# Performance work log

Hardware: AMD Instinct MI355X
Metric: run time of the kernel (lower is better)

## Reference

```python
"""One post-norm (DeepNorm) hybrid decoder layer with two parallel causal token mixers.

Inputs : x (BATCH, SEQ, D_MODEL) float32 residual stream (the LayerNorm output of the previous layer),
         stacked per-layer parameters with a leading DEPTH axis.
Output : (BATCH, SEQ, D_MODEL).

Per layer:
  proj = x @ w_in   (single combined projection, columns partitioned among
                     [q | k | v | attn SiLU gate | conv h | conv B | conv C | conv SiLU gate | merge gate logits])
  mixer A (short gated conv): yA = (B * causal_dwconv3(C * h)) * silu(gate_A) @ w_conv_out
  mixer B (dilated sliding-window attention, NoPE): 3 head groups with (window, dilation) in
          (128,1),(512,4),(2048,16); query t attends keys t, t-d, ..., t-window; group outputs per
          head slot combined with weights = softmax over groups of the row log-sum-exp (softmax denominators);
          yB = o * silu(gate_B) @ w_att_out
  merge : z = sigmoid(gA) * yA + sigmoid(gB) * yB ; out = z @ w_o
  norm  : x <- LayerNorm(alpha * x + out), alpha = (2*DEPTH)^(1/4)
"""
import jax, jax.numpy as jnp
from jax import lax
import numpy as np

D_MODEL = 1024
BATCH = 1
SEQ = 16384
DEPTH = 1

HEAD_DIM = 64
HEADS_PER_GROUP = D_MODEL // 128
ATT_GROUPS = ((128, 1), (512, 4), (2048, 16))
N_GROUPS = 3
ATT_QKV_WIDTH = N_GROUPS * HEADS_PER_GROUP * HEAD_DIM
ATT_OUT_WIDTH = HEADS_PER_GROUP * HEAD_DIM
CONV_WIDTH = D_MODEL
CONV_K = 3
DN_ALPHA = (2.0 * DEPTH) ** 0.25
DN_BETA = (8.0 * DEPTH) ** -0.25
LN_EPS = 1e-5
SECTION_WIDTHS = (ATT_QKV_WIDTH, ATT_QKV_WIDTH, ATT_QKV_WIDTH, ATT_OUT_WIDTH,
                  CONV_WIDTH, CONV_WIDTH, CONV_WIDTH, CONV_WIDTH, 2 * D_MODEL)
IN_WIDTH = 4 * ATT_QKV_WIDTH // 4 * 3 + ATT_OUT_WIDTH + 4 * CONV_WIDTH + 2 * D_MODEL
V_START = 2 * ATT_QKV_WIDTH
V_END = 3 * ATT_QKV_WIDTH


def layer_norm(x, g, b):
    xf = x.astype(jnp.float32)
    mu = jnp.mean(xf, axis=-1, keepdims=True)
    var = jnp.mean(jnp.square(xf - mu), axis=-1, keepdims=True)
    y = (xf - mu) * lax.rsqrt(var + LN_EPS) * g.astype(jnp.float32) + b.astype(jnp.float32)
    return y.astype(x.dtype)


def causal_short_conv(u, w):
    s = u.shape[1]
    up = jnp.pad(u, ((0, 0), (CONV_K - 1, 0), (0, 0)))
    y = w[0] * up[:, 0:s]
    for j in range(1, CONV_K):
        y = y + w[j] * up[:, j:j + s]
    return y


def dilated_window_attention(q, k, v, window, dilation):
    """q, k, v: [B, S, H, Dh]. Query t attends keys t - j*dilation, j = 0..window//dilation.
    Returns out [B, S, H, Dh] (float32) and row log-sum-exp [B, S, H] (float32)."""
    b, s, h, dh = q.shape
    n_win = window // dilation
    blk = n_win
    length = s // dilation
    n_blk = -(-length // blk)
    pad = n_blk * blk - length

    def to_blocks(t):
        t = t.reshape(b, length, dilation, h, dh).transpose(0, 2, 1, 3, 4)
        t = jnp.pad(t, ((0, 0), (0, 0), (0, pad), (0, 0), (0, 0)))
        return t.reshape(b, dilation, n_blk, blk, h, dh)

    def with_prev(t):
        prev = jnp.pad(t, ((0, 0), (0, 0), (1, 0), (0, 0), (0, 0), (0, 0)))[:, :, :-1]
        return jnp.concatenate([prev, t], axis=3)

    qb = to_blocks(q)
    kc = with_prev(to_blocks(k))
    vc = with_prev(to_blocks(v))

    scores = jnp.einsum('brnqhd,brnkhd->brnhqk', qb, kc,
                        preferred_element_type=jnp.float32) * (dh ** -0.5)
    q_idx = jnp.arange(blk)[:, None]
    k_idx = jnp.arange(2 * blk)[None, :] - blk
    rel = q_idx - k_idx
    blk_start = (jnp.arange(n_blk) * blk)[:, None, None]
    valid = (rel >= 0) & (rel <= n_win) & (blk_start + k_idx >= 0)
    scores = jnp.where(valid[:, None], scores, -jnp.inf)
    lse = jax.nn.logsumexp(scores, axis=-1)
    probs = jnp.exp(scores - lse[..., None])
    out = jnp.einsum('brnhqk,brnkhd->brnqhd', probs, vc.astype(jnp.float32))

    def from_blocks(t):
        rest = t.shape[4:]
        t = t.reshape((b, dilation, n_blk * blk) + rest)[:, :, :length]
        return jnp.swapaxes(t, 1, 2).reshape((b, s) + rest)

    return from_blocks(out), from_blocks(lse.transpose(0, 1, 2, 4, 3))


def hybrid_layer(x, w_in, conv_w, w_conv_out, w_att_out, b_gate, w_o, ln_g, ln_b):
    b, s, _ = x.shape
    proj = jnp.einsum('bsd,de->bse', x, w_in)
    idx = np.cumsum(SECTION_WIDTHS)[:-1]
    q, k, v, g_att, h_c, b_c, c_c, g_conv, gate_logits = jnp.split(proj, idx, axis=-1)

    q = q.reshape(b, s, N_GROUPS, HEADS_PER_GROUP, HEAD_DIM)
    k = k.reshape(b, s, N_GROUPS, HEADS_PER_GROUP, HEAD_DIM)
    v = v.reshape(b, s, N_GROUPS, HEADS_PER_GROUP, HEAD_DIM)
    outs, lses = [], []
    for gi, (window, dilation) in enumerate(ATT_GROUPS):
        o, l = dilated_window_attention(q[:, :, gi], k[:, :, gi], v[:, :, gi], window, dilation)
        outs.append(o)
        lses.append(l)
    outs = jnp.stack(outs)
    mix = jax.nn.softmax(jnp.stack(lses), axis=0)
    att = jnp.sum(mix[..., None] * outs, axis=0).reshape(b, s, ATT_OUT_WIDTH).astype(x.dtype)
    y_att = jnp.einsum('bse,ed->bsd', att * jax.nn.silu(g_att), w_att_out)

    conv = causal_short_conv(c_c * h_c, conv_w)
    y_conv = jnp.einsum('bse,ed->bsd', (b_c * conv) * jax.nn.silu(g_conv), w_conv_out)

    gates = jax.nn.sigmoid(gate_logits + b_gate)
    g_c, g_a = jnp.split(gates, 2, axis=-1)
    merged = g_c * y_conv + g_a * y_att
    out = jnp.einsum('bsd,de->bse', merged, w_o)

    return layer_norm(DN_ALPHA * x + out, ln_g, ln_b)


def setup_inputs(seed: int = 0) -> dict:
    key = jax.random.key(seed)
    ks = jax.random.split(key, 10)
    x = jax.random.normal(ks[0], (BATCH, SEQ, D_MODEL), jnp.float32)
    w_in = jax.random.normal(ks[1], (DEPTH, D_MODEL, IN_WIDTH), jnp.float32) * D_MODEL ** -0.5
    w_in = w_in.at[:, :, V_START:V_END].multiply(DN_BETA)
    conv_w = jax.random.normal(ks[2], (DEPTH, CONV_K, CONV_WIDTH), jnp.float32) * CONV_K ** -0.5
    w_conv_out = jax.random.normal(ks[3], (DEPTH, CONV_WIDTH, D_MODEL), jnp.float32) * (CONV_WIDTH ** -0.5 * DN_BETA)
    w_att_out = jax.random.normal(ks[4], (DEPTH, ATT_OUT_WIDTH, D_MODEL), jnp.float32) * (ATT_OUT_WIDTH ** -0.5 * DN_BETA)
    b_gate = jax.random.normal(ks[5], (DEPTH, 2 * D_MODEL), jnp.float32) * 0.1
    w_o = jax.random.normal(ks[6], (DEPTH, D_MODEL, D_MODEL), jnp.float32) * (D_MODEL ** -0.5 * DN_BETA)
    ln_g = 1.0 + 0.02 * jax.random.normal(ks[7], (DEPTH, D_MODEL), jnp.float32)
    ln_b = 0.02 * jax.random.normal(ks[8], (DEPTH, D_MODEL), jnp.float32)
    return {"x": x, "w_in": w_in, "conv_w": conv_w, "w_conv_out": w_conv_out,
            "w_att_out": w_att_out, "b_gate": b_gate, "w_o": w_o, "ln_g": ln_g, "ln_b": ln_b}


def reference(x, w_in, conv_w, w_conv_out, w_att_out, b_gate, w_o, ln_g, ln_b):
    h = x
    for layer in range(DEPTH):
        h = hybrid_layer(h, w_in[layer], conv_w[layer], w_conv_out[layer], w_att_out[layer],
                         b_gate[layer], w_o[layer], ln_g[layer], ln_b[layer])
    return h
```

## Files before the change

### kernel.hip

```cpp
#include <hip/hip_runtime.h>
#include <hip/hip_cooperative_groups.h>
#include <cstdio>
#include <cstdint>
namespace cg = cooperative_groups;

#ifndef N_LAUNCH_MODE
#define N_LAUNCH_MODE 1
#endif

#define LAS __attribute__((address_space(3)))
#define GAS __attribute__((address_space(1)))
typedef unsigned short bf16_t;
typedef short bf16x8 __attribute__((ext_vector_type(8)));
typedef float f32x4 __attribute__((ext_vector_type(4)));
typedef float f32x2 __attribute__((ext_vector_type(2)));
typedef float f32x16 __attribute__((ext_vector_type(16)));
typedef unsigned u32x4 __attribute__((ext_vector_type(4)));
typedef unsigned u32x2 __attribute__((ext_vector_type(2)));
typedef __bf16 bf16x2_t __attribute__((ext_vector_type(2)));

constexpr int S = 16384, D = 1024, NIN = 11264, QKVW = 1536, AW = 512;
constexpr float LN_EPS = 1e-5f;
constexpr float DN_ALPHA = 1.189207115002721f;
constexpr float C2 = 0.125f * 1.4426950408889634f;
constexpr int NPH = 8;

constexpr size_t MiB = 1u << 20;
constexpr size_t WS_XB = 0;
constexpr size_t WS_WIN = 32 * MiB;
constexpr size_t WS_WY = 54 * MiB;
constexpr size_t WS_WO = 57 * MiB;
constexpr size_t WS_QK = 59 * MiB;
constexpr size_t WS_VT = 155 * MiB;
constexpr size_t WS_OG = 203 * MiB;
constexpr size_t WS_LSE = 251 * MiB;
constexpr size_t WS_END = 253 * MiB;
constexpr size_t WS_SG = WS_QK, WS_RATIO = WS_QK + 16 * MiB, WS_GA = WS_QK + 48 * MiB, WS_A2 = WS_VT, WS_MERGED = WS_XB;

__device__ __forceinline__ unsigned cvt_pk(float lo, float hi) { f32x2 v = {lo, hi}; bf16x2_t b = __builtin_convertvector(v, bf16x2_t); return __builtin_bit_cast(unsigned, b); }
__device__ __forceinline__ float bf_lo(unsigned w) { return __uint_as_float(w << 16); }
__device__ __forceinline__ float bf_hi(unsigned w) { return __uint_as_float(w & 0xffff0000u); }
__device__ __forceinline__ float sigmoidf_(float x) { return __builtin_amdgcn_rcpf(1.0f + __expf(-x)); }
__device__ __forceinline__ float siluf_(float x) { return x * sigmoidf_(x); }

namespace pg8 {
constexpr int BM = 256, BK = 64, HALF = 128, HTB = HALF * BK * 2, STAGE_BYTES = 8 * HTB, NXCD = 8, WGM = 8;
__host__ __device__ __forceinline__ int lds_byte(int r, int c) { const int st = (r >> 4) * 2 + (c >> 5), rr = r & 15, cc = c & 31, ob = rr * 64 + cc * 2; return st * 1024 + (ob ^ (((ob >> 9) & 1) << 5)); }
__host__ __device__ __forceinline__ void stage_rc(int b, int& R, int& C) { const int st = b / 1024, sb = b % 1024, swz = sb ^ (((sb >> 9) & 1) << 5); R = (st >> 1) * 16 + swz / 64; C = (st & 1) * 32 + (swz % 64) / 2; }
__host__ __device__ __forceinline__ int perm32(int rho) { const int n = rho >> 4, i = rho & 15; return 8 * (i >> 2) + 4 * n + (i & 3); }

struct Unit { int type, pm, pn; };

struct Order {
    int nM, nN, nwg, G, c;
    __device__ void init(int nM_, int nN_, int G_, int c_) { nM = nM_; nN = nN_; nwg = nM * nN; G = G_; c = c_; }
    __device__ bool raw(int i, int& pm, int& pn) const {
        const long L = (long)i * G + c; if (L >= nwg) return false;
        int wgid = (int)L; { const int q = nwg / NXCD, r = nwg % NXCD, xcd = wgid % NXCD, off = wgid / NXCD; wgid = (xcd < r ? xcd * (q + 1) : r * (q + 1) + (xcd - r) * q) + off; }
        const int nig = WGM * nN, gid = wgid / nig, fm = gid * WGM, gsz = (nM - fm) < WGM ? (nM - fm) : WGM;
        pm = fm + ((wgid % nig) % gsz); pn = (wgid % nig) / gsz; return true;
    }
};

template <class Epi, class Sched>
__device__ __forceinline__ void gemm_phase(LAS unsigned char* lds, const int K, const Sched& S, const Epi& E) {
    const int tid = threadIdx.x, wid = __builtin_amdgcn_readfirstlane(tid >> 6), lane = tid & 63, wr = wid >> 2, wc = wid & 3, fr = lane & 15, fq = lane >> 4;
    const int nt = K / BK;
    unsigned voffA[2], vbR[2], vbC[2];
#pragma unroll
    for (int i = 0; i < 2; ++i) { int R, C; stage_rc(tid * 16 + i * 8192, R, C); const int Rb = Epi::PERM ? ((R & ~31) + perm32(R & 31)) : R;
        voffA[i] = (unsigned)(R * K + C) * 2u; vbR[i] = (unsigned)(Rb * K) * 2u; vbC[i] = (unsigned)C * 2u; }
    const size_t kstep = (size_t)(BK * 2);
    const size_t hstep = (size_t)HALF * K * 2;
    const unsigned ldsw = (unsigned)wid * 1024u;
    const int aoff = lds_byte(wr * 64 + fr, fq * 8), boff = lds_byte(wc * 32 + fr, fq * 8);
#define PG8_SA(b, h) (((b) * 2 + (h)) * HTB)
#define PG8_SB(b, h) ((4 + (b) * 2 + (h)) * HTB)
#define PG8_STAGE(bufoff, gbase, voff) do { _Pragma("unroll") for (int _i = 0; _i < 2; ++_i) \
        __builtin_amdgcn_global_load_lds((const unsigned*)((const char*)(gbase) + (voff)[_i]), (LAS unsigned*)(lds + (bufoff) + ldsw + _i * 8192), 16, 0, 0); } while (0)
#define PG8_LDA(dst, b, h) do { _Pragma("unroll") for (int m = 0; m < 4; ++m) _Pragma("unroll") for (int k = 0; k < 2; ++k) dst[m][k] = *(const LAS bf16x8*)(lds + PG8_SA(b, h) + aoff + m * 2048 + k * 1024); } while (0)
#define PG8_LDB(dst, b, h) do { _Pragma("unroll") for (int n = 0; n < 2; ++n) _Pragma("unroll") for (int k = 0; k < 2; ++k) dst[n][k] = *(const LAS bf16x8*)(lds + PG8_SB(b, h) + boff + n * 2048 + k * 1024); } while (0)
#define PG8_MMA(ai, bj, At, Bt) do { __builtin_amdgcn_s_setprio(1); _Pragma("unroll") for (int m = 0; m < 4; ++m) _Pragma("unroll") for (int n = 0; n < 2; ++n) _Pragma("unroll") for (int k = 0; k < 2; ++k) \
        acc[ai][bj][m][n] = __builtin_amdgcn_mfma_f32_16x16x32_bf16(Bt[n][k], At[m][k], acc[ai][bj][m][n], 0, 0, 0); __builtin_amdgcn_s_setprio(0); } while (0)
#define PG8_WAIT_V(n) asm volatile("s_waitcnt vmcnt(" #n ")" ::: "memory")
#define PG8_WAIT_L(n) asm volatile("s_waitcnt lgkmcnt(" #n ")" ::: "memory")
#define PG8_BAR __builtin_amdgcn_s_barrier()
#define PG8_SCHED __builtin_amdgcn_sched_barrier(0)
    Unit cur, nxt; int ui = 0;
    if (!S.next(0, cur)) return;
    f32x4 acc[2][2][4][2];
#pragma unroll
    for (int a = 0; a < 2; ++a)
#pragma unroll
        for (int b = 0; b < 2; ++b)
#pragma unroll
            for (int m = 0; m < 4; ++m)
#pragma unroll
                for (int n = 0; n < 2; ++n) acc[a][b][m][n] = (f32x4){0.f, 0.f, 0.f, 0.f};
    bf16x8 At[4][2], B0[2][2], B1[2][2];
    const char* cA; const char* cB; int cd;
    S.locate(cur, cA, cB, cd);
    size_t hstepB = hstep * (size_t)cd;
    {
    unsigned voffB[2] = {vbR[0] * (unsigned)cd + vbC[0], vbR[1] * (unsigned)cd + vbC[1]};
    PG8_STAGE(PG8_SB(0, 0), cB, voffB); PG8_STAGE(PG8_SB(0, 1), cB + hstepB, voffB); PG8_STAGE(PG8_SA(0, 0), cA, voffA); PG8_STAGE(PG8_SA(0, 1), cA + hstep, voffA);
    if (wr == 1) PG8_BAR;
    PG8_WAIT_V(2); PG8_BAR;
    PG8_STAGE(PG8_SB(1, 0), cB + kstep, voffB); PG8_STAGE(PG8_SA(1, 0), cA + kstep, voffA); PG8_STAGE(PG8_SB(1, 1), cB + hstepB + kstep, voffB);
    PG8_WAIT_V(6); PG8_BAR;
    }
    for (;;) {
        const bool has_next = S.next(ui + 1, nxt);
        const char* nA = cA; const char* nB = cB; int nd = cd;
        if (has_next) S.locate(nxt, nA, nB, nd);
        const size_t nhstepB = hstep * (size_t)nd;
        for (int t = 0; t < nt; t += 2) {
            const bool last = (t == nt - 2);
            if constexpr (Epi::HOOK_T >= 0) { if (t == Epi::HOOK_T) { int t2 = threadIdx.x; asm volatile("" : "+v"(t2)); E.hook(acc, cur, (t2 >> 8) & 1, (t2 >> 6) & 3, t2 & 15, (t2 >> 4) & 3); } }
            const char* a1 = cA + (size_t)(t + 1) * kstep;
            const char* a2 = last ? nA : cA + (size_t)(t + 2) * kstep; const char* b2 = last ? nB : cB + (size_t)(t + 2) * kstep;
            const char* a3 = a2 + kstep; const char* b3 = b2 + kstep;
            const unsigned dsel = (unsigned)(last ? nd : cd);
            unsigned vB2[2] = {vbR[0] * dsel + vbC[0], vbR[1] * dsel + vbC[1]};
            const size_t hB2 = last ? nhstepB : hstepB;
            PG8_LDB(B0, 0, 0); PG8_LDB(B1, 0, 1); PG8_SCHED; PG8_LDA(At, 0, 0); PG8_STAGE(PG8_SA(1, 1), a1 + hstep, voffA);
            PG8_WAIT_V(8); PG8_WAIT_L(0); PG8_BAR; PG8_MMA(0, 0, At, B0); PG8_MMA(0, 1, At, B1); PG8_BAR; PG8_SCHED;
            PG8_LDA(At, 0, 1); PG8_STAGE(PG8_SB(0, 0), b2, vB2); PG8_STAGE(PG8_SB(0, 1), b2 + hB2, vB2); PG8_STAGE(PG8_SA(0, 0), a2, voffA);
            PG8_WAIT_V(8); PG8_WAIT_L(0); PG8_BAR; PG8_MMA(1, 0, At, B0); PG8_MMA(1, 1, At, B1); PG8_BAR; PG8_SCHED;
            PG8_LDB(B0, 1, 0); PG8_LDB(B1, 1, 1); PG8_SCHED; PG8_LDA(At, 1, 0); PG8_STAGE(PG8_SA(0, 1), a2 + hstep, voffA);
            PG8_WAIT_V(8); PG8_WAIT_L(0); PG8_BAR; PG8_MMA(0, 0, At, B0); PG8_MMA(0, 1, At, B1); PG8_BAR; PG8_SCHED;
            PG8_LDA(At, 1, 1); PG8_STAGE(PG8_SB(1, 0), b3, vB2); PG8_STAGE(PG8_SB(1, 1), b3 + hB2, vB2); PG8_STAGE(PG8_SA(1, 0), a3, voffA);
            PG8_WAIT_V(8); PG8_WAIT_L(0); PG8_BAR; PG8_MMA(1, 0, At, B0); PG8_MMA(1, 1, At, B1); PG8_BAR; PG8_SCHED;
        }
        if (wr == 0) PG8_BAR;
        { int t2 = threadIdx.x; asm volatile("" : "+v"(t2)); E(acc, cur, (t2 >> 8) & 1, (t2 >> 6) & 3, t2 & 15, (t2 >> 4) & 3); }
        if (!has_next) break;
#pragma unroll
        for (int a = 0; a < 2; ++a)
#pragma unroll
            for (int b = 0; b < 2; ++b)
#pragma unroll
                for (int m = 0; m < 4; ++m)
#pragma unroll
                    for (int n = 0; n < 2; ++n) acc[a][b][m][n] = (f32x4){0.f, 0.f, 0.f, 0.f};
        cur = nxt; cA = nA; cB = nB; cd = nd; hstepB = nhstepB; ++ui;
        if (wr == 1) PG8_BAR;
    }
    PG8_WAIT_V(0);
    PG8_BAR;
#undef PG8_SA
#undef PG8_SB
#undef PG8_STAGE
#undef PG8_LDA
#undef PG8_LDB
#undef PG8_MMA
#undef PG8_WAIT_V
#undef PG8_WAIT_L
#undef PG8_BAR
#undef PG8_SCHED
}
}
using pg8::Unit;

__device__ __forceinline__ u32x4 pack8(const f32x4 a, const f32x4 b) { u32x4 w; w.x = cvt_pk(a[0], a[1]); w.y = cvt_pk(a[2], a[3]); w.z = cvt_pk(b[0], b[1]); w.w = cvt_pk(b[2], b[3]); return w; }

struct SchedIn {
    pg8::Order o; int part; const char* XB; const char* WIN;
    __device__ __forceinline__ bool next(int i, Unit& u) const {
        int pm, vn; if (!o.raw(i, pm, vn)) return false;
        if (part == 0) {
            if (vn < 12) { u.type = 0; u.pm = pm; u.pn = vn; }
            else if (vn < 26) { u.type = 0; u.pm = pm; u.pn = vn + 8; }
            else { u.type = 1; u.pm = vn - 26; u.pn = pm; }
        } else {
            u.type = 0; u.pm = pm; u.pn = vn < 2 ? 34 + vn : (vn < 4 ? 16 + vn : 32 + vn);
        }
        return true;
    }
    __device__ __forceinline__ void locate(const Unit& u, const char*& A, const char*& B, int& dB) const {
        if (u.type == 0) { A = XB + (size_t)u.pm * 256 * D * 2; B = WIN + (size_t)u.pn * 256 * D * 2; dB = 1; }
        else { const int g = u.pm >> 1, dsh = 2 * g, b0 = u.pn * 256, r = b0 >> (14 - dsh), l0 = b0 & ((16384 >> dsh) - 1);
               A = WIN + (size_t)(12 + u.pm) * 256 * D * 2; B = XB + (size_t)((l0 << dsh) + r) * D * 2; dB = 1 << dsh; }
    }
};
struct EpiIn {
    static constexpr bool PERM = true; static constexpr int HOOK_T = -1;
    bf16_t *QK, *VT, *SG, *U, *P, *RATIO, *GA; const float* b_gate;
    __device__ __forceinline__ void hook(f32x4 (&)[2][2][4][2], const Unit&, int, int, int, int) const {}
    __device__ __forceinline__ void operator()(const f32x4 (&acc)[2][2][4][2], const Unit& u, int wr, int wc, int fr, int fq) const {
        const int cl = wc * 32 + 8 * fq;
        if (u.type == 1) {
            bf16_t* base = VT + (size_t)(u.pm * 256 + wr * 64 + fr) * S + u.pn * 256 + cl;
#pragma unroll
            for (int ai = 0; ai < 2; ++ai)
#pragma unroll
                for (int m = 0; m < 4; ++m) { bf16_t* rowp = base + (size_t)(ai * 128 + m * 16) * S;
#pragma unroll
                    for (int bj = 0; bj < 2; ++bj) *(u32x4*)(rowp + bj * 128) = pack8(acc[ai][bj][m][0], acc[ai][bj][m][1]); }
            return;
        }
        const int row0 = u.pm * 256 + wr * 64 + fr, wt = u.pn;
        if (wt < 12) {
            const float sc = wt < 6 ? C2 : 1.0f;
            bf16_t* base = QK + (size_t)row0 * 3072 + wt * 256 + cl;
#pragma unroll
            for (int ai = 0; ai < 2; ++ai)
#pragma unroll
                for (int m = 0; m < 4; ++m) { bf16_t* rowp = base + (size_t)(ai * 128 + m * 16) * 3072;
#pragma unroll
                    for (int bj = 0; bj < 2; ++bj) *(u32x4*)(rowp + bj * 128) = pack8(acc[ai][bj][m][0] * sc, acc[ai][bj][m][1] * sc); }
        } else if (wt < 20) {
            bf16_t* base = SG + (size_t)row0 * AW + (wt - 18) * 256 + cl;
#pragma unroll
            for (int ai = 0; ai < 2; ++ai)
#pragma unroll
                for (int m = 0; m < 4; ++m) { bf16_t* rowp = base + (size_t)(ai * 128 + m * 16) * AW;
#pragma unroll
                    for (int bj = 0; bj < 2; ++bj) { f32x4 v0 = acc[ai][bj][m][0], v1 = acc[ai][bj][m][1];
#pragma unroll
                        for (int j = 0; j < 4; ++j) { v0[j] = siluf_(v0[j]); v1[j] = siluf_(v1[j]); }
                        *(u32x4*)(rowp + bj * 128) = pack8(v0, v1); } }
        } else if (wt < 36) {
            const bool isU = wt < 28;
            bf16_t* base = (isU ? U + (size_t)(wt - 20) * 128 : P + (size_t)(wt - 28) * 128) + (size_t)row0 * D + cl;
#pragma unroll
            for (int ai = 0; ai < 2; ++ai)
#pragma unroll
                for (int m = 0; m < 4; ++m) { bf16_t* rowp = base + (size_t)(ai * 128 + m * 16) * D;
                    f32x4 v0 = acc[ai][1][m][0], v1 = acc[ai][1][m][1];
                    if (!isU) {
#pragma unroll
                        for (int j = 0; j < 4; ++j) { v0[j] = siluf_(v0[j]); v1[j] = siluf_(v1[j]); } }
                    v0 = v0 * acc[ai][0][m][0]; v1 = v1 * acc[ai][0][m][1];
                    *(u32x4*)rowp = pack8(v0, v1); }
        } else {
            const int ch = (wt - 36) * 128 + cl;
            const f32x4 bc0 = *(const f32x4*)(b_gate + ch), bc1 = *(const f32x4*)(b_gate + ch + 4), ba0 = *(const f32x4*)(b_gate + D + ch), ba1 = *(const f32x4*)(b_gate + D + ch + 4);
#pragma unroll
            for (int ai = 0; ai < 2; ++ai)
#pragma unroll
                for (int m = 0; m < 4; ++m) { const size_t off = (size_t)(row0 + ai * 128 + m * 16) * D + ch;
                    f32x4 c0 = acc[ai][0][m][0] + bc0, c1 = acc[ai][0][m][1] + bc1, a0 = acc[ai][1][m][0] + ba0, a1 = acc[ai][1][m][1] + ba1;
                    f32x4 r0, r1, g0, g1;
#pragma unroll
                    for (int j = 0; j < 4; ++j) { const float ea0 = 1.0f + __expf(-a0[j]), ea1 = 1.0f + __expf(-a1[j]);
                        g0[j] = __builtin_amdgcn_rcpf(ea0); g1[j] = __builtin_amdgcn_rcpf(ea1);
                        r0[j] = ea0 * sigmoidf_(c0[j]); r1[j] = ea1 * sigmoidf_(c1[j]); }
                    *(u32x4*)(RATIO + off) = pack8(r0, r1); *(u32x4*)(GA + off) = pack8(g0, g1); }
        }
    }
};

struct SchedPlain {
    pg8::Order o; const char* A; const char* Bt; int K;
    __device__ __forceinline__ bool next(int i, Unit& u) const { u.type = 0; return o.raw(i, u.pm, u.pn); }
    __device__ __forceinline__ void locate(const Unit& u, const char*& a, const char*& b, int& dB) const { a = A + (size_t)u.pm * 256 * K * 2; b = Bt + (size_t)u.pn * 256 * K * 2; dB = 1; }
};
struct EpiY {
    static constexpr bool PERM = true; static constexpr int HOOK_T = 16;
    const bf16_t *RATIO, *GA; bf16_t* MERGED;
    __device__ __forceinline__ void hook(f32x4 (&acc)[2][2][4][2], const Unit& u, int wr, int wc, int fr, int fq) const {
        const bf16_t* base = RATIO + (size_t)(u.pm * 256 + wr * 64 + fr) * D + u.pn * 256 + wc * 32 + 8 * fq;
#pragma unroll
        for (int ai = 0; ai < 2; ++ai) {
#pragma unroll
            for (int m = 0; m < 4; ++m)
#pragma unroll
                for (int bj = 0; bj < 2; ++bj) { const u32x4 w = *(const u32x4*)(base + (size_t)(ai * 128 + m * 16) * D + bj * 128);
                    acc[ai][bj][m][0] = acc[ai][bj][m][0] * (f32x4){bf_lo(w.x), bf_hi(w.x), bf_lo(w.y), bf_hi(w.y)};
                    acc[ai][bj][m][1] = acc[ai][bj][m][1] * (f32x4){bf_lo(w.z), bf_hi(w.z), bf_lo(w.w), bf_hi(w.w)}; }
            asm volatile("" ::: "memory");
        }
    }
    __device__ __forceinline__ void operator()(const f32x4 (&acc)[2][2][4][2], const Unit& u, int wr, int wc, int fr, int fq) const {
        const size_t off0 = (size_t)(u.pm * 256 + wr * 64 + fr) * D + u.pn * 256 + wc * 32 + 8 * fq;
#pragma unroll
        for (int ai = 0; ai < 2; ++ai) {
#pragma unroll
            for (int m = 0; m < 4; ++m)
#pragma unroll
                for (int bj = 0; bj < 2; ++bj) { const size_t off = off0 + (size_t)(ai * 128 + m * 16) * D + bj * 128; const u32x4 w = *(const u32x4*)(GA + off);
                    const f32x4 v0 = acc[ai][bj][m][0] * (f32x4){bf_lo(w.x), bf_hi(w.x), bf_lo(w.y), bf_hi(w.y)};
                    const f32x4 v1 = acc[ai][bj][m][1] * (f32x4){bf_lo(w.z), bf_hi(w.z), bf_lo(w.w), bf_hi(w.w)};
                    *(u32x4*)(MERGED + off) = pack8(v0, v1); }
            asm volatile("" ::: "memory");
        }
    }
};
struct EpiO {
    static constexpr bool PERM = false; static constexpr int HOOK_T = -1;
    const float* x; float* out;
    __device__ __forceinline__ void hook(f32x4 (&)[2][2][4][2], const Unit&, int, int, int, int) const {}
    __device__ __forceinline__ void operator()(const f32x4 (&acc)[2][2][4][2], const Unit& u, int wr, int wc, int fr, int fq) const {
        const size_t off0 = (size_t)(u.pm * 256 + wr * 64 + fr) * D + u.pn * 256 + wc * 32 + 4 * fq;
#pragma unroll
        for (int ai = 0; ai < 2; ++ai)
#pragma unroll
            for (int m = 0; m < 4; ++m)
#pragma unroll
                for (int bj = 0; bj < 2; ++bj)
#pragma unroll
                    for (int n = 0; n < 2; ++n) { const size_t off = off0 + (size_t)(ai * 128 + m * 16) * D + bj * 128 + n * 16;
                        const f32x4 xv = *(const f32x4*)(x + off); *(f32x4*)(out + off) = xv * DN_ALPHA + acc[ai][bj][m][n]; }
    }
};

__device__ __forceinline__ unsigned f2bf(float f) { unsigned u = __builtin_bit_cast(unsigned, f); return (u + 0x7fffu + ((u >> 16) & 1u)) >> 16; }
__device__ __forceinline__ unsigned pk2(float lo, float hi) { return f2bf(lo) | (f2bf(hi) << 16); }
__device__ __forceinline__ void p0_transpose_item(const float* W, int N, bf16_t* WT, int ldk, int koff, int drow, int k0, int n0, LAS float* scr, int lane) {
#pragma unroll 8
    for (int i = 0; i < 32; ++i) { const int kk = 2 * i + (lane >> 5); scr[kk * 33 + (lane & 31)] = W[(size_t)(k0 + kk) * N + n0 + (lane & 31)]; }
    asm volatile("s_waitcnt lgkmcnt(0)" ::: "memory");
    const int c = lane & 7;
#pragma unroll
    for (int j = 0; j < 4; ++j) { const int n = (lane >> 3) + 8 * j; const LAS float* s = scr + (8 * c) * 33 + n;
        u32x4 o; o.x = pk2(s[0 * 33], s[1 * 33]); o.y = pk2(s[2 * 33], s[3 * 33]); o.z = pk2(s[4 * 33], s[5 * 33]); o.w = pk2(s[6 * 33], s[7 * 33]);
        *(u32x4*)(WT + (size_t)(drow + n) * ldk + koff + k0 + 8 * c) = o; }
    asm volatile("s_waitcnt lgkmcnt(0)" ::: "memory");
}
__device__ __forceinline__ int drow_win(int n) {
    if (n < 5120) return n;
    const int sec = (n - 5120) >> 10, c = (n - 5120) & 1023;
    const int base = (sec == 0 || sec == 2) ? 5120 : ((sec == 1 || sec == 3) ? 7168 : 9216);
    const int half = (sec == 2 || sec == 3 || sec == 5) ? 1 : 0;
    return base + (c >> 7) * 256 + half * 128 + (c & 127);
}

__device__ __forceinline__ void attn_unit(int u, const bf16_t* __restrict__ QK, const bf16_t* __restrict__ VT, bf16_t* __restrict__ OG, float* __restrict__ LSE, int wid, int lane) {
    const int g = u >> 9, rem = u & 511, h = rem >> 6, blk = rem & 63;
    const int dsh = 2 * g, L = 16384 >> dsh;
    const int b0 = blk * 256, r = b0 >> (14 - dsh), l0 = b0 & (L - 1);
    const int lq0 = l0 + 32 * wid;
    const int q = lane & 31, hh = lane >> 5;
    const int colq = g * 512 + h * 64;
    const bf16_t* qp = QK + (size_t)(((lq0 + q) << dsh) + r) * 3072 + colq + 8 * hh;
    bf16x8 qf[4];
#pragma unroll
    for (int ks = 0; ks < 4; ++ks) qf[ks] = *(const bf16x8*)(qp + 16 * ks);
    const int pi = (q & 19) | ((q & 4) << 1) | ((q & 8) >> 1);
    const bool first = (l0 == 0);
    f32x16 s[5];
#pragma unroll
    for (int c = 0; c < 5; ++c) {
        const bool valid = !(first && (wid + c < 4));
        if (valid) {
            const int kl = lq0 - 128 + 32 * c + pi;
            const bf16_t* kp = QK + (size_t)((kl << dsh) + r) * 3072 + QKVW + colq + 8 * hh;
            f32x16 a = {0.f, 0.f, 0.f, 0.f, 0.f, 0.f, 0.f, 0.f, 0.f, 0.f, 0.f, 0.f, 0.f, 0.f, 0.f, 0.f};
#pragma unroll
            for (int ks = 0; ks < 4; ++ks) { const bf16x8 kf = *(const bf16x8*)(kp + 16 * ks); a = __builtin_amdgcn_mfma_f32_32x32x16_bf16(kf, qf[ks], a, 0, 0, 0); }
            s[c] = a;
        } else {
#pragma unroll
            for (int i = 0; i < 16; ++i) s[c][i] = -INFINITY;
        }
    }
#pragma unroll
    for (int i = 0; i < 16; ++i) { const int ko = 16 * (i >> 3) + 8 * hh + (i & 7); if (ko < q) s[0][i] = -INFINITY; if (ko > q) s[4][i] = -INFINITY; }
    float m = -INFINITY;
#pragma unroll
    for (int c = 0; c < 5; ++c)
#pragma unroll
        for (int i = 0; i < 16; ++i) m = fmaxf(m, s[c][i]);
    m = fmaxf(m, __shfl_xor(m, 32));
    float l = 0.f;
#pragma unroll
    for (int c = 0; c < 5; ++c)
#pragma unroll
        for (int i = 0; i < 16; ++i) { const float p = __builtin_amdgcn_exp2f(s[c][i] - m); s[c][i] = p; l += p; }
    l += __shfl_xor(l, 32);
    f32x16 o[2];
#pragma unroll
    for (int e = 0; e < 2; ++e)
#pragma unroll
        for (int i = 0; i < 16; ++i) o[e][i] = 0.f;
    const bf16_t* vp = VT + (size_t)(colq + q) * S + (size_t)r * L + lq0 - 128 + 8 * hh;
#pragma unroll
    for (int c = 0; c < 5; ++c) {
        const bool valid = !(first && (wid + c < 4));
        if (valid) {
#pragma unroll
            for (int st = 0; st < 2; ++st) {
                u32x4 pw; pw.x = cvt_pk(s[c][8 * st + 0], s[c][8 * st + 1]); pw.y = cvt_pk(s[c][8 * st + 2], s[c][8 * st + 3]); pw.z = cvt_pk(s[c][8 * st + 4], s[c][8 * st + 5]); pw.w = cvt_pk(s[c][8 * st + 6], s[c][8 * st + 7]);
                const bf16x8 pf = __builtin_bit_cast(bf16x8, pw);
#pragma unroll
                for (int e = 0; e < 2; ++e) { const bf16x8 vf = *(const bf16x8*)(vp + (size_t)(32 * e) * S + 32 * c + 16 * st);
                    o[e] = __builtin_amdgcn_mfma_f32_32x32x16_bf16(vf, pf, o[e], 0, 0, 0); }
            }
        }
    }
    const float inv = 1.0f / l, lse2 = m + __builtin_amdgcn_logf(l);
    const int token = ((lq0 + q) << dsh) + r;
    bf16_t* op = OG + ((size_t)g * S + token) * AW + h * 64 + 4 * hh;
#pragma unroll
    for (int e = 0; e < 2; ++e)
#pragma unroll
        for (int a = 0; a < 4; ++a) { u32x2 w; w.x = cvt_pk(o[e][4 * a] * inv, o[e][4 * a + 1] * inv); w.y = cvt_pk(o[e][4 * a + 2] * inv, o[e][4 * a + 3] * inv);
            *(u32x2*)(op + 32 * e + 8 * a) = w; }
    if (hh == 0) LSE[((size_t)g * S + token) * 8 + h] = lse2;
}

constexpr int RING_BYTES = 131072, LDS_BYTES = 147456;
struct Args { const float* in[9]; float* out; unsigned char* ws; int lo, hi; };

__device__ __forceinline__ float wave_sum(float v) {
#pragma unroll
    for (int o = 1; o < 64; o <<= 1) v += __shfl_xor(v, o);
    return v;
}

__global__ void __launch_bounds__(512, 2) fwd(Args a) {
    extern __shared__ __attribute__((aligned(16))) unsigned char lds_raw[];
    LAS unsigned char* lds = (LAS unsigned char*)lds_raw;
    const int tid = threadIdx.x, lane = tid & 63, wave = __builtin_amdgcn_readfirstlane(tid >> 6);
    const int G = gridDim.x, bx = blockIdx.x;
    const int vcu = (G % 8 == 0) ? (bx % 8) * (G / 8) + bx / 8 : bx;
    const int gw = vcu * 8 + wave, NGW = G * 8;
#define PTRS() \
    const float* x = a.in[0]; const float* w_in = a.in[1]; const float* conv_w = a.in[2]; const float* w_co = a.in[3]; const float* w_ao = a.in[4]; \
    const float* b_gate = a.in[5]; const float* w_o = a.in[6]; const float* ln_g = a.in[7]; const float* ln_b = a.in[8]; \
    unsigned char* ws = a.ws; float* out = a.out; \
    bf16_t* XB = (bf16_t*)(ws + WS_XB); bf16_t* WIN = (bf16_t*)(ws + WS_WIN); bf16_t* WY = (bf16_t*)(ws + WS_WY); bf16_t* WO = (bf16_t*)(ws + WS_WO); \
    bf16_t* QK = (bf16_t*)(ws + WS_QK); bf16_t* VT = (bf16_t*)(ws + WS_VT); bf16_t* OG = (bf16_t*)(ws + WS_OG); float* LSE = (float*)(ws + WS_LSE); \
    bf16_t* SG = (bf16_t*)(ws + WS_SG); bf16_t* RATIO = (bf16_t*)(ws + WS_RATIO); bf16_t* GA = (bf16_t*)(ws + WS_GA); bf16_t* A2 = (bf16_t*)(ws + WS_A2); \
    bf16_t* MERGED = (bf16_t*)(ws + WS_MERGED); \
    bf16_t* U = (bf16_t*)out; bf16_t* P = (bf16_t*)out + (size_t)S * D; \
    (void)x; (void)w_in; (void)conv_w; (void)w_co; (void)w_ao; (void)b_gate; (void)w_o; (void)ln_g; (void)ln_b; (void)XB; (void)WIN; (void)WY; (void)WO; (void)QK; (void)VT; (void)OG; (void)LSE; \
    (void)SG; (void)RATIO; (void)GA; (void)A2; (void)MERGED; (void)U; (void)P;
    const int lo = a.lo, hi = a.hi;
#define IN(k) (lo <= (k) && (k) < hi)
#define SEAM(k) do { if (IN(k) && IN((k) + 1)) { cg::this_grid().sync(); } } while (0)

    if (IN(0)) {
        PTRS();
        for (size_t i = (size_t)bx * 512 + tid; i < (size_t)S * D / 8; i += (size_t)G * 512) {
            const f32x4 v0 = *(const f32x4*)(x + i * 8), v1 = *(const f32x4*)(x + i * 8 + 4);
            *(u32x4*)(XB + i * 8) = pack8(v0, v1);
        }
        LAS float* scr = (LAS float*)(lds + wave * 16384);
        constexpr int I_IN = 16 * (NIN / 32), I_CO = 16 * 32, I_AO = 8 * 32, I_O = 16 * 32, NITEMS = I_IN + I_CO + I_AO + I_O;
        for (int it = gw; it < NITEMS; it += NGW) {
            int r = it;
            if (r < I_IN) { const int kb = r / (NIN / 32), nb = r % (NIN / 32); p0_transpose_item(w_in, NIN, WIN, D, 0, drow_win(nb * 32), kb * 64, nb * 32, scr, lane); continue; } r -= I_IN;
            if (r < I_CO) { const int kb = r / 32, nb = r % 32; p0_transpose_item(w_co, D, WY, 1536, 0, nb * 32, kb * 64, nb * 32, scr, lane); continue; } r -= I_CO;
            if (r < I_AO) { const int kb = r / 32, nb = r % 32; p0_transpose_item(w_ao, D, WY, 1536, 1024, nb * 32, kb * 64, nb * 32, scr, lane); continue; } r -= I_AO;
            { const int kb = r / 32, nb = r % 32; p0_transpose_item(w_o, D, WO, D, 0, nb * 32, kb * 64, nb * 32, scr, lane); }
        }
        __syncthreads();
    }
    SEAM(0);

    if (IN(1)) {
        PTRS();
        SchedIn Sc; Sc.o.init(64, 32, G, bx); Sc.part = 0; Sc.XB = (const char*)XB; Sc.WIN = (const char*)WIN;
        EpiIn E{QK, VT, SG, U, P, RATIO, GA, b_gate};
        pg8::gemm_phase<EpiIn, SchedIn>(lds, D, Sc, E);
    }
    SEAM(1);

    if (IN(2)) {
        PTRS();
        for (int u = vcu; u < 1536; u += G) attn_unit(u, QK, VT, OG, LSE, wave, lane);
    }
    SEAM(2);

    if (IN(3)) {
        PTRS();
        SchedIn Sc; Sc.o.init(64, 12, G, bx); Sc.part = 1; Sc.XB = (const char*)XB; Sc.WIN = (const char*)WIN;
        EpiIn E{QK, VT, SG, U, P, RATIO, GA, b_gate};
        pg8::gemm_phase<EpiIn, SchedIn>(lds, D, Sc, E);
    }
    SEAM(3);

    if (IN(4)) {
        PTRS();
        for (size_t idx = (size_t)bx * 512 + tid; idx < (size_t)S * 192; idx += (size_t)G * 512) {
            const int t = (int)(idx / 192), c8 = (int)(idx % 192);
            if (c8 < 128) {
                const int ch = c8 * 8;
                const u32x4 pw = *(const u32x4*)(P + (size_t)t * D + ch);
                const u32x4 u0 = *(const u32x4*)(U + (size_t)t * D + ch);
                u32x4 u1 = {0u, 0u, 0u, 0u}, u2 = {0u, 0u, 0u, 0u};
                if (t >= 1) u1 = *(const u32x4*)(U + (size_t)(t - 1) * D + ch);
                if (t >= 2) u2 = *(const u32x4*)(U + (size_t)(t - 2) * D + ch);
                float r[8];
#pragma unroll
                for (int j = 0; j < 4; ++j) {
                    const unsigned wp = pw[j], w0 = u0[j], w1 = u1[j], w2 = u2[j];
                    const int c0 = ch + 2 * j, c1 = c0 + 1;
                    r[2 * j] = bf_lo(wp) * (conv_w[c0] * bf_lo(w2) + conv_w[D + c0] * bf_lo(w1) + conv_w[2 * D + c0] * bf_lo(w0));
                    r[2 * j + 1] = bf_hi(wp) * (conv_w[c1] * bf_hi(w2) + conv_w[D + c1] * bf_hi(w1) + conv_w[2 * D + c1] * bf_hi(w0));
                }
                u32x4 ov; ov.x = cvt_pk(r[0], r[1]); ov.y = cvt_pk(r[2], r[3]); ov.z = cvt_pk(r[4], r[5]); ov.w = cvt_pk(r[6], r[7]);
                *(u32x4*)(A2 + (size_t)t * 1536 + ch) = ov;
            } else {
                const int col = (c8 - 128) * 8, h = col >> 6;
                const float l0 = LSE[((size_t)0 * S + t) * 8 + h], l1 = LSE[((size_t)1 * S + t) * 8 + h], l2 = LSE[((size_t)2 * S + t) * 8 + h];
                const float mx = fmaxf(l0, fmaxf(l1, l2));
                float e0 = __builtin_amdgcn_exp2f(l0 - mx), e1 = __builtin_amdgcn_exp2f(l1 - mx), e2 = __builtin_amdgcn_exp2f(l2 - mx);
                const float inv = 1.0f / (e0 + e1 + e2); e0 *= inv; e1 *= inv; e2 *= inv;
                const u32x4 o0 = *(const u32x4*)(OG + ((size_t)0 * S + t) * AW + col), o1 = *(const u32x4*)(OG + ((size_t)1 * S + t) * AW + col), o2 = *(const u32x4*)(OG + ((size_t)2 * S + t) * AW + col);
                const u32x4 sg = *(const u32x4*)(SG + (size_t)t * AW + col);
                float r[8];
#pragma unroll
                for (int j = 0; j < 4; ++j) {
                    r[2 * j] = bf_lo(sg[j]) * (e0 * bf_lo(o0[j]) + e1 * bf_lo(o1[j]) + e2 * bf_lo(o2[j]));
                    r[2 * j + 1] = bf_hi(sg[j]) * (e0 * bf_hi(o0[j]) + e1 * bf_hi(o1[j]) + e2 * bf_hi(o2[j]));
                }
                u32x4 ov; ov.x = cvt_pk(r[0], r[1]); ov.y = cvt_pk(r[2], r[3]); ov.z = cvt_pk(r[4], r[5]); ov.w = cvt_pk(r[6], r[7]);
                *(u32x4*)(A2 + (size_t)t * 1536 + 1024 + col) = ov;
            }
        }
    }
    SEAM(4);

    if (IN(5)) {
        PTRS();
        SchedPlain Sc; Sc.o.init(64, 4, G, bx); Sc.A = (const char*)A2; Sc.Bt = (const char*)WY; Sc.K = 1536;
        EpiY E{RATIO, GA, MERGED};
        pg8::gemm_phase<EpiY, SchedPlain>(lds, 1536, Sc, E);
    }
    SEAM(5);

    if (IN(6)) {
        PTRS();
        SchedPlain Sc; Sc.o.init(64, 4, G, bx); Sc.A = (const char*)MERGED; Sc.Bt = (const char*)WO; Sc.K = D;
        EpiO E{x, out};
        pg8::gemm_phase<EpiO, SchedPlain>(lds, D, Sc, E);
    }
    SEAM(6);

    if (IN(7)) {
        PTRS();
        f32x4 gv[4], bv[4];
#pragma unroll
        for (int j = 0; j < 4; ++j) { gv[j] = *((const f32x4*)ln_g + lane + 64 * j); bv[j] = *((const f32x4*)ln_b + lane + 64 * j); }
        for (int mrow = gw; mrow < S; mrow += NGW) {
            f32x4* xr = (f32x4*)(out + (size_t)mrow * D) + lane;
            f32x4 v[4]; float s = 0.f;
#pragma unroll
            for (int j = 0; j < 4; ++j) { v[j] = xr[64 * j]; s += (v[j].x + v[j].y) + (v[j].z + v[j].w); }
            const float mean = wave_sum(s) * (1.f / D); float s2 = 0.f;
#pragma unroll
            for (int j = 0; j < 4; ++j) { v[j] = v[j] - mean; s2 += (v[j].x * v[j].x + v[j].y * v[j].y) + (v[j].z * v[j].z + v[j].w * v[j].w); }
            const float rstd = 1.f / sqrtf(wave_sum(s2) * (1.f / D) + LN_EPS);
#pragma unroll
            for (int j = 0; j < 4; ++j) xr[64 * j] = v[j] * rstd * gv[j] + bv[j];
        }
    }
#undef IN
#undef SEAM
}

extern "C" void kernel_launch(void* const* d_in, const int* in_sizes, int n_in, void* d_out, int out_size, void* d_ws, size_t ws_size, hipStream_t stream) {
    static int grid = 0;
    if (grid == 0) {
        if (n_in != 9 || in_sizes[0] != S * D || in_sizes[1] != D * NIN || out_size != S * D || ws_size < WS_END) {
            fprintf(stderr, "kernel_launch: unexpected shapes (n_in %d, in0 %d, in1 %d, out %d, ws %zu)\n", n_in, n_in > 0 ? in_sizes[0] : -1, n_in > 1 ? in_sizes[1] : -1, out_size, ws_size); grid = -1; return; }
        int dev = 0, cus = 0, per_cu = 0;
        hipGetDevice(&dev); hipDeviceGetAttribute(&cus, hipDeviceAttributeMultiprocessorCount, dev);
        hipFuncSetAttribute((const void*)fwd, hipFuncAttributeMaxDynamicSharedMemorySize, LDS_BYTES);
        hipOccupancyMaxActiveBlocksPerMultiprocessor(&per_cu, (const void*)fwd, 512, LDS_BYTES);
        if (per_cu < 1) { fprintf(stderr, "kernel_launch: occupancy query says %d blocks/CU\n", per_cu); per_cu = 1; }
        (void)hipGetLastError();
        grid = cus;
    }
    if (grid < 0) return;
    Args a{};
    for (int i = 0; i < 9; ++i) a.in[i] = (const float*)d_in[i];
    a.out = (float*)d_out; a.ws = (unsigned char*)d_ws;
#if N_LAUNCH_MODE == 1
    a.lo = 0; a.hi = NPH;
    void* args[] = {&a};
    hipError_t e = hipLaunchCooperativeKernel((const void*)fwd, dim3(grid), dim3(512), args, LDS_BYTES, stream);
    if (e != hipSuccess) fprintf(stderr, "cooperative launch failed: %s (grid %d)\n", hipGetErrorString(e), grid);
#else
    for (int p = 0; p < NPH; ++p) { a.lo = p; a.hi = p + 1; hipLaunchKernelGGL(fwd, dim3(grid), dim3(512), LDS_BYTES, stream, a); }
#endif
}
```

Before: 834.0 us.

## Replace cooperative grid sync with hierarchical per-XCD atomic barrier

Replaces cg::this_grid().sync() between phases with a custom two-level barrier. Blocks first gather per-XCD counters, then one leader per XCD joins a top-level counter, and the other blocks spin on a per-XCD generation word. Barrier words sit in a new workspace region that is zeroed with a memset before each launch. A DUP_PHASE macro for repeating one phase is also added, but it is off by default. The aim is to cut cross-die atomic traffic at each phase seam, at the cost of an extra memset launch and a timeout/spin path that could misbehave.

```diff
diff --git a/kernel.hip b/kernel.hip
--- a/kernel.hip
+++ b/kernel.hip
@@ -8,6 +8,9 @@
 #define N_LAUNCH_MODE 1
 #endif
 
+#ifndef DUP_PHASE
+#define DUP_PHASE -1
+#endif
 #define LAS __attribute__((address_space(3)))
 #define GAS __attribute__((address_space(1)))
 typedef unsigned short bf16_t;
@@ -34,7 +37,8 @@
 constexpr size_t WS_VT = 155 * MiB;
 constexpr size_t WS_OG = 203 * MiB;
 constexpr size_t WS_LSE = 251 * MiB;
-constexpr size_t WS_END = 253 * MiB;
+constexpr size_t WS_CTL = 253 * MiB, CTL_BYTES = 16384;
+constexpr size_t WS_END = 254 * MiB;
 constexpr size_t WS_SG = WS_QK, WS_RATIO = WS_QK + 16 * MiB, WS_GA = WS_QK + 48 * MiB, WS_A2 = WS_VT, WS_MERGED = WS_XB;
 
 __device__ __forceinline__ unsigned cvt_pk(float lo, float hi) { f32x2 v = {lo, hi}; bf16x2_t b = __builtin_convertvector(v, bf16x2_t); return __builtin_bit_cast(unsigned, b); }
@@ -400,6 +404,67 @@
     if (hh == 0) LSE[((size_t)g * S + token) * 8 + h] = lse2;
 }
 
+#define XB_TMO      128
+#define XB_XCNT(j)  (256  + 64 * (j))
+#define XB_XSUB(j)  (1280 + 64 * (j))
+#define XB_XGEN(j)  (2304 + 64 * (j))
+#define XB_TOP      3328
+#define XB_TOPGEN   3392
+#define XCD_BAR_WORDS 3456
+#define XB_SPIN_CAP (1u << 18)
+__device__ __forceinline__ unsigned xb_ld(unsigned* p)              { return __hip_atomic_load(p, __ATOMIC_RELAXED, __HIP_MEMORY_SCOPE_AGENT); }
+__device__ __forceinline__ unsigned xb_add(unsigned* p, unsigned v) { return __hip_atomic_fetch_add(p, v, __ATOMIC_RELAXED, __HIP_MEMORY_SCOPE_AGENT); }
+__device__ __forceinline__ unsigned xb_xcc_id() { return (unsigned)__builtin_amdgcn_s_getreg((3 << 11) | 20) & 0xFu; }
+#define XB_SPIN(cond, bar) do { unsigned _sp = 0; while (cond) { __builtin_amdgcn_s_sleep(1); \
+    if ((++_sp & 255u) == 0u) { if (xb_ld(&(bar)[XB_TMO])) break; if (_sp > XB_SPIN_CAP) { atomicAdd(&(bar)[XB_TMO], 1u); break; } } } } while (0)
+struct XcdBarrier { unsigned* bar; unsigned x; volatile LAS unsigned* st; };
+__device__ __forceinline__ XcdBarrier xcd_barrier_post(unsigned* bar, volatile LAS unsigned* st) {
+    XcdBarrier b; b.bar = bar; b.x = xb_xcc_id(); b.st = st;
+    if (threadIdx.x == 0) (void)xb_add(&bar[XB_XCNT(b.x)], 1u);
+    return b;
+}
+__device__ __forceinline__ void xcd_barrier_complete(unsigned* bar, unsigned x, unsigned& nloc, unsigned& nx) {
+    const unsigned G = gridDim.x * gridDim.y * gridDim.z;
+    unsigned sum, cnt, mine, sp = 0u;
+    for (;;) {
+        sum = 0u; cnt = 0u; mine = 0u;
+#pragma unroll
+        for (unsigned j = 0; j < 16; ++j) { const unsigned c = xb_ld(&bar[XB_XCNT(j)]); sum += c; cnt += (c > 0u) ? 1u : 0u; mine = (j == x) ? c : mine; }
+        if (sum == G) break;
+        __builtin_amdgcn_s_sleep(1);
+        if ((++sp & 255u) == 0u) { if (xb_ld(&bar[XB_TMO])) break; if (sp > XB_SPIN_CAP) { atomicAdd(&bar[XB_TMO], 1u); break; } }
+    }
+    nloc = mine > 0u ? mine : 1u; nx = cnt > 0u ? cnt : 1u;
+}
+__device__ __forceinline__ void xcd_barrier(const XcdBarrier& b) {
+    asm volatile("s_waitcnt vmcnt(0)" ::: "memory");
+    __syncthreads();
+    if (threadIdx.x == 0) {
+        unsigned* bar = b.bar;
+        __builtin_amdgcn_s_waitcnt(0);
+        unsigned nloc = b.st[0], nx = b.st[1];
+        if (nloc == 0u) { xcd_barrier_complete(bar, b.x, nloc, nx); b.st[0] = nloc; b.st[1] = nx; }
+        const unsigned old = xb_add(&bar[XB_XSUB(b.x)], 1u);
+        const unsigned gen = old / nloc;
+        if (old + 1u == (gen + 1u) * nloc) {
+            __builtin_amdgcn_fence(__ATOMIC_RELEASE, "agent");
+            asm volatile("s_waitcnt vmcnt(0)" ::: "memory");
+            const unsigned og = xb_add(&bar[XB_TOP], 1u);
+            const unsigned tg = og / nx;
+            if (og + 1u == (tg + 1u) * nx) xb_add(&bar[XB_TOPGEN], 1u);
+            else XB_SPIN(xb_ld(&bar[XB_TOPGEN]) == tg, bar);
+            __builtin_amdgcn_fence(__ATOMIC_ACQUIRE, "agent");
+            xb_add(&bar[XB_XGEN(b.x)], 1u);
+            asm volatile("s_waitcnt vmcnt(0)" ::: "memory");
+        } else {
+            XB_SPIN(xb_ld(&bar[XB_XGEN(b.x)]) == gen, bar);
+            __builtin_amdgcn_fence(__ATOMIC_ACQUIRE, "agent");
+            asm volatile("s_waitcnt vmcnt(0)" ::: "memory");
+        }
+    }
+    __syncthreads();
+}
+
 constexpr int RING_BYTES = 131072, LDS_BYTES = 147456;
 struct Args { const float* in[9]; float* out; unsigned char* ws; int lo, hi; };
 
@@ -429,9 +494,14 @@
     (void)SG; (void)RATIO; (void)GA; (void)A2; (void)MERGED; (void)U; (void)P;
     const int lo = a.lo, hi = a.hi;
 #define IN(k) (lo <= (k) && (k) < hi)
-#define SEAM(k) do { if (IN(k) && IN((k) + 1)) { cg::this_grid().sync(); } } while (0)
-
-    if (IN(0)) {
+    volatile LAS unsigned* MISC = (volatile LAS unsigned*)(lds + RING_BYTES + 256);
+    if (tid < 8) MISC[tid] = 0u;
+    __syncthreads();
+    XcdBarrier bar = xcd_barrier_post((unsigned*)(a.ws + WS_CTL), MISC);
+    if (a.hi > 1000) cg::this_grid().sync();
+#define SEAM(k) do { if (IN(k) && IN((k) + 1)) { xcd_barrier(bar); } } while (0)
+
+    if (IN(0)) for (int rep_ = 0; rep_ < ((DUP_PHASE == 0) ? 2 : 1); ++rep_) {
         PTRS();
         for (size_t i = (size_t)bx * 512 + tid; i < (size_t)S * D / 8; i += (size_t)G * 512) {
             const f32x4 v0 = *(const f32x4*)(x + i * 8), v1 = *(const f32x4*)(x + i * 8 + 4);
@@ -450,7 +520,7 @@
     }
     SEAM(0);
 
-    if (IN(1)) {
+    if (IN(1)) for (int rep_ = 0; rep_ < ((DUP_PHASE == 1) ? 2 : 1); ++rep_) {
         PTRS();
         SchedIn Sc; Sc.o.init(64, 32, G, bx); Sc.part = 0; Sc.XB = (const char*)XB; Sc.WIN = (const char*)WIN;
         EpiIn E{QK, VT, SG, U, P, RATIO, GA, b_gate};
@@ -458,13 +528,13 @@
     }
     SEAM(1);
 
-    if (IN(2)) {
+    if (IN(2)) for (int rep_ = 0; rep_ < ((DUP_PHASE == 2) ? 2 : 1); ++rep_) {
         PTRS();
         for (int u = vcu; u < 1536; u += G) attn_unit(u, QK, VT, OG, LSE, wave, lane);
     }
     SEAM(2);
 
-    if (IN(3)) {
+    if (IN(3)) for (int rep_ = 0; rep_ < ((DUP_PHASE == 3) ? 2 : 1); ++rep_) {
         PTRS();
         SchedIn Sc; Sc.o.init(64, 12, G, bx); Sc.part = 1; Sc.XB = (const char*)XB; Sc.WIN = (const char*)WIN;
         EpiIn E{QK, VT, SG, U, P, RATIO, GA, b_gate};
@@ -472,7 +542,7 @@
     }
     SEAM(3);
 
-    if (IN(4)) {
+    if (IN(4)) for (int rep_ = 0; rep_ < ((DUP_PHASE == 4) ? 2 : 1); ++rep_) {
         PTRS();
         for (size_t idx = (size_t)bx * 512 + tid; idx < (size_t)S * 192; idx += (size_t)G * 512) {
             const int t = (int)(idx / 192), c8 = (int)(idx % 192);
@@ -514,7 +584,7 @@
     }
     SEAM(4);
 
-    if (IN(5)) {
+    if (IN(5)) for (int rep_ = 0; rep_ < ((DUP_PHASE == 5) ? 2 : 1); ++rep_) {
         PTRS();
         SchedPlain Sc; Sc.o.init(64, 4, G, bx); Sc.A = (const char*)A2; Sc.Bt = (const char*)WY; Sc.K = 1536;
         EpiY E{RATIO, GA, MERGED};
@@ -522,7 +592,7 @@
     }
     SEAM(5);
 
-    if (IN(6)) {
+    if (IN(6)) for (int rep_ = 0; rep_ < ((DUP_PHASE == 6) ? 2 : 1); ++rep_) {
         PTRS();
         SchedPlain Sc; Sc.o.init(64, 4, G, bx); Sc.A = (const char*)MERGED; Sc.Bt = (const char*)WO; Sc.K = D;
         EpiO E{x, out};
@@ -566,6 +636,7 @@
         grid = cus;
     }
     if (grid < 0) return;
+    if (hipMemsetAsync((char*)d_ws + WS_CTL, 0, CTL_BYTES, stream) != hipSuccess) { fprintf(stderr, "kernel_launch: memset of the barrier words failed\n"); return; }
     Args a{};
     for (int i = 0; i < 9; ++i) a.in[i] = (const float*)d_in[i];
     a.out = (float*)d_out; a.ws = (unsigned char*)d_ws;
```

Result: faster. 676.7 us (-18.9%).
